# Optimization experiments

Measured on AMD Instinct MI355X. Metric: run time of the kernel, lower is better.

Reference implementation:

```python
"""Two layers of a hybrid streaming encoder trunk (interleaved multi-scale pooling / GLA mixers,
each followed by a SwiGLU FFN and a Gemma-3n-style gated per-layer input embedding), run for
two request groups sharing the same parameters.

Inputs:
  x_prompt   (BATCH, SEQ, D_MODEL)          first SEQ frames of BATCH new streams (positions 0..SEQ-1)
  x_sample   (DEC_BATCH, DEC_SEQ, D_MODEL)  next DEC_SEQ frames of DEC_BATCH running streams
  state_pool (N_POOL_LAYERS, DEC_BATCH, POOL_HIST, D_MODEL)  last 15 normalised input rows of each pooling layer
  state_gla  (N_GLA_LAYERS, DEC_BATCH, GLA_HEADS, GLA_DK, GLA_DV)  GLA recurrent matrix state
  p_prompt   (DEPTH, BATCH, SEQ, PLE_DIM), p_sample (DEPTH, DEC_BATCH, DEC_SEQ, PLE_DIM)  per-layer inputs
  followed by the weights.
Output tuple:
  (y_prompt          (BATCH, SEQ, D_MODEL),
   y_sample          (DEC_BATCH, DEC_SEQ, D_MODEL),
   pool_state_prompt (N_POOL_LAYERS, BATCH, POOL_HIST, D_MODEL),
   pool_state_sample (N_POOL_LAYERS, DEC_BATCH, POOL_HIST, D_MODEL),
   gla_state_prompt  (N_GLA_LAYERS, BATCH, GLA_HEADS, GLA_DK, GLA_DV),
   gla_state_sample  (N_GLA_LAYERS, DEC_BATCH, GLA_HEADS, GLA_DK, GLA_DV))
"""
import jax, jax.numpy as jnp
from jax import lax

D_MODEL = 1024
BATCH = 4
SEQ = 4096
DEPTH = 2
DEC_BATCH = 16
DEC_SEQ = 16
PAST_LEN = 2048

CHUNK = 64
N_MIXERS = 2
N_POOL_LAYERS = (DEPTH + 1) // 2
N_GLA_LAYERS = DEPTH // 2
POOL_WINDOWS = (2, 4, 8, 16)
N_POOL_GROUPS = len(POOL_WINDOWS)
POOL_GROUP = D_MODEL // N_POOL_GROUPS
POOL_HIST = max(POOL_WINDOWS) - 1
GLA_HEADS = 4
GLA_KEY_DIM = D_MODEL // 2
GLA_VAL_DIM = D_MODEL
GLA_DK = GLA_KEY_DIM // GLA_HEADS
GLA_DV = GLA_VAL_DIM // GLA_HEADS
GLA_GATE_RANK = 16
GLA_GATE_NORMALIZER = 16.0
GLA_IN = 2 * GLA_KEY_DIM + 2 * GLA_VAL_DIM + GLA_GATE_RANK
D_FF = -(-8 * D_MODEL // (3 * 256)) * 256
PLE_DIM = 256
EPS = 1e-6


def rmsnorm(x, g):
    xf = x.astype(jnp.float32)
    y = xf * lax.rsqrt(jnp.mean(xf * xf, axis=-1, keepdims=True) + EPS)
    return (y * g.astype(jnp.float32)).astype(x.dtype)


def pool_mixer(xn, hist, start, w_pool, b_pool, scale):
    """Causal multi-scale pooling: per channel group, trailing mean over w frames minus the frame.
    xn (B,T,D); hist (B,POOL_HIST,D) preceding normalised rows; start = absolute position of xn[:,0]."""
    B, T, D = xn.shape
    full = jnp.concatenate([hist.astype(xn.dtype), xn], axis=1).astype(jnp.float32)
    csum = jnp.concatenate([jnp.zeros((B, 1, D), jnp.float32), jnp.cumsum(full, axis=1)], axis=1)
    pos = start + jnp.arange(T)
    diffs = []
    for gi, w in enumerate(POOL_WINDOWS):
        sl = slice(gi * POOL_GROUP, (gi + 1) * POOL_GROUP)
        hi = csum[:, POOL_HIST + 1:, sl]
        lo = csum[:, POOL_HIST + 1 - w:POOL_HIST + 1 - w + T, sl]
        cnt = jnp.minimum(w, pos + 1).astype(jnp.float32)
        diffs.append((hi - lo) / cnt[None, :, None] - full[:, POOL_HIST:, sl])
    d = jnp.stack(diffs, axis=2)
    y = jnp.einsum('btgc,gcd->btgd', d, w_pool.astype(jnp.float32)).reshape(B, T, D)
    y = (y + b_pool.astype(jnp.float32)) * scale.astype(jnp.float32)
    return y.astype(xn.dtype), full[:, -POOL_HIST:].astype(xn.dtype)


def gla_recurrence(q, k, v, log_a, s0):
    """Per-token GLA: S_t = diag(a_t) S_{t-1} + k_t v_t^T, o_t = q_t^T S_t, in blocks of CHUNK.
    q,k,log_a (B,T,H,DK); v (B,T,H,DV); s0 (B,H,DK,DV). Returns o (B,T,H,DV), S_T."""
    B, T = q.shape[:2]
    L = min(CHUNK, T)
    nb = T // L
    mask = jnp.tril(jnp.ones((L, L), dtype=bool))

    def to_blocks(t):
        return t.reshape(B, nb, L, *t.shape[2:]).swapaxes(0, 1)

    def step(S, xs):
        qb, kb, vb, gb = xs
        b = jnp.cumsum(gb, axis=1)
        q_dec = qb * jnp.exp(b)
        k_inv = kb * jnp.exp(-b)
        scores = jnp.where(mask, jnp.einsum('blhk,bmhk->bhlm', q_dec, k_inv), 0.0)
        o = jnp.einsum('bhlm,bmhv->blhv', scores, vb) + jnp.einsum('blhk,bhkv->blhv', q_dec, S)
        b_last = b[:, -1]
        k_end = kb * jnp.exp(b_last[:, None] - b)
        S_new = jnp.exp(b_last)[..., None] * S + jnp.einsum('blhk,blhv->bhkv', k_end, vb)
        return S_new, o

    S_fin, o = lax.scan(step, s0, (to_blocks(q), to_blocks(k), to_blocks(v), to_blocks(log_a)))
    return o.swapaxes(0, 1).reshape(B, T, GLA_HEADS, GLA_DV), S_fin


def gla_mixer(xn, s0, w_in, w_gate_up, b_gate, norm_w, w_out):
    B, T, _ = xn.shape
    proj = xn @ w_in
    q, k, v, g, gr = jnp.split(proj, [GLA_KEY_DIM, 2 * GLA_KEY_DIM, 2 * GLA_KEY_DIM + GLA_VAL_DIM,
                                      2 * GLA_KEY_DIM + 2 * GLA_VAL_DIM], axis=-1)
    log_a = jax.nn.log_sigmoid((gr @ w_gate_up + b_gate).astype(jnp.float32)) / GLA_GATE_NORMALIZER
    hk = (B, T, GLA_HEADS, GLA_DK)
    qh = q.astype(jnp.float32).reshape(hk) * (GLA_DK ** -0.5)
    kh = k.astype(jnp.float32).reshape(hk)
    vh = v.astype(jnp.float32).reshape(B, T, GLA_HEADS, GLA_DV)
    o, S = gla_recurrence(qh, kh, vh, log_a.reshape(hk), s0.astype(jnp.float32))
    o = o * lax.rsqrt(jnp.mean(o * o, axis=-1, keepdims=True) + EPS) * norm_w.astype(jnp.float32)
    o = o.reshape(B, T, GLA_VAL_DIM) * jax.nn.silu(g.astype(jnp.float32))
    return (o.astype(xn.dtype) @ w_out).astype(xn.dtype), S


def swiglu(xn, w_gate, w_up, w_down):
    return (jax.nn.silu(xn @ w_gate) * (xn @ w_up)) @ w_down


def trunk(x, p, pool_hist, gla_s0, start, norm_mix, norm_ffn, norm_ple, norm_final,
          w_pool, b_pool, pool_scale, w_gla_in, w_gla_gate_up, b_gla_gate, gla_norm, w_gla_out,
          w_ffn_gate, w_ffn_up, w_ffn_down, w_ple_proj, w_ple_gate):
    h = x
    pool_states, gla_states = [], []
    for i in range(DEPTH):
        j = i // N_MIXERS
        xn = rmsnorm(h, norm_mix[i])
        if i % N_MIXERS == 0:
            out, st = pool_mixer(xn, pool_hist[j], start, w_pool[j], b_pool[j], pool_scale[j])
            pool_states.append(st)
        else:
            out, st = gla_mixer(xn, gla_s0[j], w_gla_in[j], w_gla_gate_up[j], b_gla_gate[j],
                                gla_norm[j], w_gla_out[j])
            gla_states.append(st)
        h = h + out
        h = h + swiglu(rmsnorm(h, norm_ffn[i]), w_ffn_gate[i], w_ffn_up[i], w_ffn_down[i])
        gate = jax.nn.sigmoid(rmsnorm(h, norm_ple[i]) @ w_ple_gate[i])
        h = h + gate * (p[i].astype(h.dtype) @ w_ple_proj[i])
    return rmsnorm(h, norm_final), jnp.stack(pool_states), jnp.stack(gla_states)


def setup_inputs(seed: int = 0) -> dict:
    key = jax.random.key(seed)
    ks = jax.random.split(key, 32)
    f32 = jnp.float32

    def nrm(k, shape, scale=1.0):
        return jax.random.normal(k, shape, f32) * scale

    def gain(k, shape):
        return 1.0 + 0.05 * jax.random.normal(k, shape, f32)

    return {
        "x_prompt": nrm(ks[0], (BATCH, SEQ, D_MODEL)),
        "x_sample": nrm(ks[1], (DEC_BATCH, DEC_SEQ, D_MODEL)),
        "state_pool": nrm(ks[2], (N_POOL_LAYERS, DEC_BATCH, POOL_HIST, D_MODEL)),
        "state_gla": nrm(ks[3], (N_GLA_LAYERS, DEC_BATCH, GLA_HEADS, GLA_DK, GLA_DV), 0.5),
        "p_prompt": nrm(ks[4], (DEPTH, BATCH, SEQ, PLE_DIM)),
        "p_sample": nrm(ks[5], (DEPTH, DEC_BATCH, DEC_SEQ, PLE_DIM)),
        "norm_mix": gain(ks[6], (DEPTH, D_MODEL)),
        "norm_ffn": gain(ks[7], (DEPTH, D_MODEL)),
        "norm_ple": gain(ks[8], (DEPTH, D_MODEL)),
        "norm_final": gain(ks[9], (D_MODEL,)),
        "w_pool": nrm(ks[10], (N_POOL_LAYERS, N_POOL_GROUPS, POOL_GROUP, POOL_GROUP), POOL_GROUP ** -0.5),
        "b_pool": nrm(ks[11], (N_POOL_LAYERS, D_MODEL), 0.02),
        "pool_scale": 0.5 + 0.05 * jax.random.normal(ks[12], (N_POOL_LAYERS, D_MODEL), f32),
        "w_gla_in": nrm(ks[13], (N_GLA_LAYERS, D_MODEL, GLA_IN), D_MODEL ** -0.5),
        "w_gla_gate_up": nrm(ks[14], (N_GLA_LAYERS, GLA_GATE_RANK, GLA_KEY_DIM), GLA_GATE_RANK ** -0.5),
        "b_gla_gate": nrm(ks[15], (N_GLA_LAYERS, GLA_KEY_DIM), 0.1),
        "gla_norm": gain(ks[16], (N_GLA_LAYERS, GLA_DV)),
        "w_gla_out": nrm(ks[17], (N_GLA_LAYERS, GLA_VAL_DIM, D_MODEL), GLA_VAL_DIM ** -0.5),
        "w_ffn_gate": nrm(ks[18], (DEPTH, D_MODEL, D_FF), D_MODEL ** -0.5),
        "w_ffn_up": nrm(ks[19], (DEPTH, D_MODEL, D_FF), D_MODEL ** -0.5),
        "w_ffn_down": nrm(ks[20], (DEPTH, D_FF, D_MODEL), D_FF ** -0.5),
        "w_ple_proj": nrm(ks[21], (DEPTH, PLE_DIM, D_MODEL), PLE_DIM ** -0.5),
        "w_ple_gate": nrm(ks[22], (DEPTH, D_MODEL, D_MODEL), D_MODEL ** -0.5),
    }


def reference(x_prompt, x_sample, state_pool, state_gla, p_prompt, p_sample,
              norm_mix, norm_ffn, norm_ple, norm_final, w_pool, b_pool, pool_scale,
              w_gla_in, w_gla_gate_up, b_gla_gate, gla_norm, w_gla_out,
              w_ffn_gate, w_ffn_up, w_ffn_down, w_ple_proj, w_ple_gate):
    weights = (norm_mix, norm_ffn, norm_ple, norm_final, w_pool, b_pool, pool_scale,
               w_gla_in, w_gla_gate_up, b_gla_gate, gla_norm, w_gla_out,
               w_ffn_gate, w_ffn_up, w_ffn_down, w_ple_proj, w_ple_gate)
    b = x_prompt.shape[0]
    pool_hist0 = jnp.zeros((N_POOL_LAYERS, b, POOL_HIST, D_MODEL), x_prompt.dtype)
    gla_s00 = jnp.zeros((N_GLA_LAYERS, b, GLA_HEADS, GLA_DK, GLA_DV), jnp.float32)
    y_prompt, pool_state_prompt, gla_state_prompt = trunk(
        x_prompt, p_prompt, pool_hist0, gla_s00, 0, *weights)
    y_sample, pool_state_sample, gla_state_sample = trunk(
        x_sample, p_sample, state_pool, state_gla, PAST_LEN, *weights)
    return (y_prompt, y_sample, pool_state_prompt, pool_state_sample, gla_state_prompt, gla_state_sample)
```

## Files before the change

### kernel.hip

```cpp
#include <hip/hip_runtime.h>
#include <hip/hip_cooperative_groups.h>
#include <cstdio>
namespace cg = cooperative_groups;

#define LAS __attribute__((address_space(3)))
typedef unsigned short bf16_t;
typedef short bf16x8 __attribute__((ext_vector_type(8)));
typedef float f32x4 __attribute__((ext_vector_type(4)));
typedef float f32x2 __attribute__((ext_vector_type(2)));
typedef unsigned u32x4 __attribute__((ext_vector_type(4)));
typedef unsigned u32x2 __attribute__((ext_vector_type(2)));

constexpr int D = 1024, MP_ROWS = 16384, MS_ROWS = 256, M = MP_ROWS + MS_ROWS, SEQ = 4096, DFF = 2816, PLE = 256;
constexpr int GIN = 3088, DK = 128, DV = 256, NH = 4, KEYD = 512;
constexpr int MPAD = M + 64;
constexpr int NITEM = 1024 + 64;
constexpr float EPS = 1e-6f;
constexpr int NT = 512;
constexpr int LDS_MAIN = 131072;
constexpr int LDS_BYTES = LDS_MAIN + 16;
#ifndef PHMASK
#define PHMASK 0xFFFF
#endif
#define EN(n) (((PHMASK) >> (n)) & 1)
// ... 346 lines not shown
                const int r = EPI_ROW(u, ai, m); const float ri = rinv_of(ris[ai][m]);
                f32x4 o[2];
#pragma unroll
                for (int n = 0; n < 2; ++n) { const f32x4 gt = acc[ai][0][m][n] * ri, up = acc[ai][1][m][n] * ri;
#pragma unroll
                    for (int j = 0; j < 4; ++j) o[n][j] = siluf_(gt[j]) * up[j]; }
                *(u32x4*)(act + (size_t)r * DFF + u.pn * 128 + wc * 32 + 8 * fq) = pack8(o[0], o[1]); }
    }
};
struct EpiBf {
    bf16_t* O; int ldc;
    static constexpr bool HAS_SSQ = false; float* ssq;
    __device__ __forceinline__ float apply8(int r, int c, const f32x4 a0, const f32x4 a1) const { *(u32x4*)(O + (size_t)r * ldc + c) = pack8(a0, a1); return 0.f; }
    __device__ __forceinline__ void operator()(const AccT& acc, const pg8::Unit& u, int wr, int wc, int fr, int fq) const {
        asm volatile("" : "+v"(fr), "+v"(fq), "+s"(wr), "+s"(wc));
#pragma unroll
        for (int ai = 0; ai < 2; ++ai)
#pragma unroll
            for (int m = 0; m < 4; ++m) { const int r = EPI_ROW(u, ai, m);
#pragma unroll
                for (int bj = 0; bj < 2; ++bj) { const int c = EPI_COL(u, bj); *(u32x4*)(O + (size_t)r * ldc + c) = pack8(acc[ai][bj][m][0], acc[ai][bj][m][1]); } }
    }
};
struct EpiQKG {
    bf16_t* q; bf16_t* k; bf16_t* g; const float* ssq_in;
    static constexpr bool HAS_SSQ = false; float* ssq;
    __device__ __forceinline__ float apply8(int r, int c, const f32x4 a0, const f32x4 a1) const {
        bf16_t* base; int ldc, cc; float sc = 1.0f;
        if (c < 512) { base = q; ldc = KEYD; cc = c; sc = 0.08838834764831845f; } else if (c < 1024) { base = k; ldc = KEYD; cc = c - 512; } else { base = g; ldc = D; cc = c - 1024; }
        const float ri = rinv_of(ssq_in[r]) * sc; *(u32x4*)(base + (size_t)r * ldc + cc) = pack8(a0 * ri, a1 * ri); return 0.f; }
    __device__ __forceinline__ void operator()(const AccT& acc, const pg8::Unit& u, int wr, int wc, int fr, int fq) const {
        asm volatile("" : "+v"(fr), "+v"(fq), "+s"(wr), "+s"(wc));
        bf16_t* base; int ldc, ct; float sc = 1.0f;
        if (u.pn < 2) { base = q; ldc = KEYD; ct = u.pn; sc = 0.08838834764831845f; } else if (u.pn < 4) { base = k; ldc = KEYD; ct = u.pn - 2; } else { base = g; ldc = D; ct = u.pn - 4; }
        float ris[2][4];
#pragma unroll
        for (int ai = 0; ai < 2; ++ai)
#pragma unroll
            for (int m = 0; m < 4; ++m) ris[ai][m] = ssq_in[EPI_ROW(u, ai, m)];
#pragma unroll
        for (int ai = 0; ai < 2; ++ai)
#pragma unroll
            for (int m = 0; m < 4; ++m) { const int r = EPI_ROW(u, ai, m); const float ri = rinv_of(ris[ai][m]) * sc;
#pragma unroll
                for (int bj = 0; bj < 2; ++bj) { const int c = ct * 256 + bj * 128 + wc * 32 + 8 * fq;
                    *(u32x4*)(base + (size_t)r * ldc + c) = pack8(acc[ai][bj][m][0] * ri, acc[ai][bj][m][1] * ri); } }
    }
};
struct EpiVT {
    bf16_t* vT; const float* ssq_in;
    static constexpr bool HAS_SSQ = false; float* ssq;
    __device__ __forceinline__ float apply8(int r, int c, const f32x4 a0, const f32x4 a1) const {
        const float ri = rinv_of(ssq_in[r]); const u32x4 w = pack8(a0 * ri, a1 * ri); bf16_t* p = vT + (size_t)c * MPAD + r;
        p[0] = (bf16_t)(w.x & 0xffffu); p[MPAD] = (bf16_t)(w.x >> 16); p[2 * (size_t)MPAD] = (bf16_t)(w.y & 0xffffu); p[3 * (size_t)MPAD] = (bf16_t)(w.y >> 16);
        p[4 * (size_t)MPAD] = (bf16_t)(w.z & 0xffffu); p[5 * (size_t)MPAD] = (bf16_t)(w.z >> 16); p[6 * (size_t)MPAD] = (bf16_t)(w.w & 0xffffu); p[7 * (size_t)MPAD] = (bf16_t)(w.w >> 16); return 0.f; }
    __device__ __forceinline__ void operator()(const AccT& acc, const pg8::Unit& u, int wr, int wc, int fr, int fq) const {
        asm volatile("" : "+v"(fr), "+v"(fq), "+s"(wr), "+s"(wc));
        f32x4 rs[2][2];
#pragma unroll
        for (int bj = 0; bj < 2; ++bj) { const int c = EPI_COL(u, bj); const f32x4 s0 = *(const f32x4*)(ssq_in + c), s1 = *(const f32x4*)(ssq_in + c + 4);
#pragma unroll
            for (int j = 0; j < 4; ++j) { rs[bj][0][j] = rinv_of(s0[j]); rs[bj][1][j] = rinv_of(s1[j]); } }
#pragma unroll
        for (int ai = 0; ai < 2; ++ai)
#pragma unroll
            for (int m = 0; m < 4; ++m) { const int r = EPI_ROW(u, ai, m);
#pragma unroll
                for (int bj = 0; bj < 2; ++bj) { const int c = EPI_COL(u, bj);
                    *(u32x4*)(vT + (size_t)r * MPAD + c) = pack8(acc[ai][bj][m][0] * rs[bj][0], acc[ai][bj][m][1] * rs[bj][1]); } }
    }
};


template <class Epi>
__device__ __forceinline__ void small_gemm(unsigned char* lds, const bf16_t* A, int lda, const bf16_t* Bt, int ldb, int K, int ncol_tiles, int a_grp_off, const Epi& E, int first = -1, int stride = 0) {
    int tid = threadIdx.x; asm volatile("" : "+v"(tid));
    const int wid = tid >> 6, lane = tid & 63, fr = lane & 15, fq = lane >> 4;
    float* part = (float*)lds;
    const int kw = K >> 3, ksteps = kw >> 5;
    if (first < 0) { first = blockIdx.x; stride = gridDim.x; }
    for (int tile = first; tile < 8 * ncol_tiles; tile += stride) {
        const int rt = tile & 7, ct = tile >> 3, r0 = MP_ROWS + 32 * rt, c0 = 32 * ct;
        const bf16_t* ap = A + (size_t)(r0 + fr) * lda + (c0 >> 8) * a_grp_off + wid * kw + 8 * fq;
        const bf16_t* bp = Bt + (size_t)(c0 + fr) * ldb + wid * kw + 8 * fq;
        f32x4 acc[2][2];
#pragma unroll
        for (int i = 0; i < 2; ++i)
#pragma unroll
            for (int j = 0; j < 2; ++j) acc[i][j] = (f32x4){0.f, 0.f, 0.f, 0.f};
        for (int s0 = 0; s0 < ksteps; s0 += 4) {
            bf16x8 a0[4], a1[4], b0[4], b1[4];
#pragma unroll
            for (int j = 0; j < 4; ++j) if (s0 + j < ksteps) { const int s = s0 + j;
                a0[j] = *(const bf16x8*)(ap + 32 * s); a1[j] = *(const bf16x8*)(ap + (size_t)16 * lda + 32 * s);
                b0[j] = *(const bf16x8*)(bp + 32 * s); b1[j] = *(const bf16x8*)(bp + (size_t)16 * ldb + 32 * s); }
#pragma unroll
            for (int j = 0; j < 4; ++j) if (s0 + j < ksteps) {
                acc[0][0] = __builtin_amdgcn_mfma_f32_16x16x32_bf16(b0[j], a0[j], acc[0][0], 0, 0, 0); acc[0][1] = __builtin_amdgcn_mfma_f32_16x16x32_bf16(b1[j], a0[j], acc[0][1], 0, 0, 0);
                acc[1][0] = __builtin_amdgcn_mfma_f32_16x16x32_bf16(b0[j], a1[j], acc[1][0], 0, 0, 0); acc[1][1] = __builtin_amdgcn_mfma_f32_16x16x32_bf16(b1[j], a1[j], acc[1][1], 0, 0, 0); } }
#pragma unroll
        for (int i = 0; i < 2; ++i)
#pragma unroll
            for (int j = 0; j < 2; ++j) *(f32x4*)(part + (wid * 32 + 16 * i + fr) * 36 + 16 * j + 4 * fq) = acc[i][j];
        __syncthreads();
        if (tid < 128) { const int row = tid >> 2, oct = tid & 3; f32x4 v0 = (f32x4){0.f, 0.f, 0.f, 0.f}, v1 = v0;
#pragma unroll
            for (int w = 0; w < 8; ++w) { v0 += *(const f32x4*)(part + (w * 32 + row) * 36 + 8 * oct); v1 += *(const f32x4*)(part + (w * 32 + row) * 36 + 8 * oct + 4); }
            float sq = E.apply8(r0 + row, c0 + 8 * oct, v0, v1);
            if (Epi::HAS_SSQ) { sq += __shfl_xor(sq, 1); sq += __shfl_xor(sq, 2); if (oct == 0) atomicAdd(E.ssq + r0 + row, sq); } }
        __syncthreads();
    }
}

__device__ __forceinline__ void transpose_tile(const float* src, int ldsrc, int k0, int n0, bf16_t* dst, int ldd, const float* gain, int rowmode, float* T) {
    const int tid = threadIdx.x;
    { const int kk = tid >> 4, n4 = (tid & 15) * 4; const float* gp = gain ? gain : src;
        const f32x4 v0 = *(const f32x4*)(src + (size_t)(k0 + kk) * ldsrc + n0 + n4), v1 = *(const f32x4*)(src + (size_t)(k0 + kk + 32) * ldsrc + n0 + n4);
        float g0 = gp[k0 + kk], g1 = gp[k0 + kk + 32]; if (!gain) { g0 = 1.0f; g1 = 1.0f; }
#pragma unroll
        for (int j = 0; j < 4; ++j) { T[(n4 + j) * 65 + kk] = v0[j] * g0; T[(n4 + j) * 65 + kk + 32] = v1[j] * g1; } }
    __syncthreads();
    { const int n = tid >> 3, k8 = (tid & 7) * 8; const float* tp = T + n * 65 + k8; u32x4 w;
        w.x = cvt_pk_bf16(tp[0], tp[1]); w.y = cvt_pk_bf16(tp[2], tp[3]); w.z = cvt_pk_bf16(tp[4], tp[5]); w.w = cvt_pk_bf16(tp[6], tp[7]);
        const int nn = n0 + n; int row;
        if (rowmode == 1) row = (nn >> 7) * 256 + (nn & 127);
        else if (rowmode == 2) row = (nn >> 7) * 256 + 128 + (nn & 127);
        else if (rowmode == 3) row = nn < 1024 ? nn : (nn < 2048 ? nn + 1024 : nn - 1024);
        else row = nn;
        *(u32x4*)(dst + (size_t)row * ldd + k0 + k8) = w; }
    __syncthreads();
}

__device__ __forceinline__ void weight_tile(const Params& P, int t, float* T) {
    unsigned char* ws = P.ws;
    {
        int j = t; const float* src; int ldsrc, nkt, nnt; bf16_t* dst; int ldd; const float* gain = nullptr; int rowmode = 0;
        if (j < 64) { const int gi = j >> 4; j &= 15; src = P.in[10] + (size_t)gi * 65536; ldsrc = 256; nkt = 4; nnt = 4; dst = (bf16_t*)(ws + O_WP) + (size_t)gi * 65536; ldd = 256; }
        else if ((j -= 64) < 2816) { const int q = j / 704; j %= 704; const int layer = q >> 1, up = q & 1; src = P.in[up ? 19 : 18] + (size_t)layer * 1024 * 2816; ldsrc = 2816; nkt = 16; nnt = 44;
            dst = (bf16_t*)(ws + O_WGU) + (size_t)layer * 5632 * 1024; ldd = 1024; gain = P.in[7] + layer * 1024; rowmode = 1 + up; }
        else if ((j -= 2816) < 1408) { const int layer = j / 704; j %= 704; src = P.in[20] + (size_t)layer * 2816 * 1024; ldsrc = 1024; nkt = 44; nnt = 16; dst = (bf16_t*)(ws + O_WD) + (size_t)layer * 1024 * 2816; ldd = 2816; }
        else if ((j -= 1408) < 512) { const int layer = j >> 8; j &= 255; src = P.in[22] + (size_t)layer * 1024 * 1024; ldsrc = 1024; nkt = 16; nnt = 16; dst = (bf16_t*)(ws + O_WPG) + (size_t)layer * 1024 * 1024; ldd = 1024; gain = P.in[8] + layer * 1024; }
        else if ((j -= 512) < 128) { const int layer = j >> 6; j &= 63; src = P.in[21] + (size_t)layer * 256 * 1024; ldsrc = 1024; nkt = 4; nnt = 16; dst = (bf16_t*)(ws + O_WPP) + (size_t)layer * 1024 * 256; ldd = 256; }
        else if ((j -= 128) < 768) { src = P.in[13]; ldsrc = GIN; nkt = 16; nnt = 48; dst = (bf16_t*)(ws + O_WIN); ldd = 1024; gain = P.in[6] + 1024; rowmode = 3; }
        else { j -= 768; src = P.in[17]; ldsrc = 1024; nkt = 16; nnt = 16; dst = (bf16_t*)(ws + O_WO); ldd = 1024; }
        const int kt = j / nnt, ntile = j % nnt; (void)nkt;
        transpose_tile(src, ldsrc, kt * 64, ntile * 64, dst, ldd, gain, rowmode, T);
    }
}
constexpr int N_EARLY = 3264, N_DEFER = 2688;
__device__ __forceinline__ int early_tile(int k) { if (k < 1472) return k; k -= 1472; if (k < 704) return 2880 + k; k -= 704; if (k < 256) return 4288 + k; k -= 256; if (k < 64) return 4800 + k; k -= 64; return 4928 + k; }
__device__ __forceinline__ int defer_tile(int k) { if (k < 1408) return 1472 + k; k -= 1408; if (k < 704) return 3584 + k; k -= 704; if (k < 256) return 4544 + k; k -= 256; if (k < 64) return 4864 + k; k -= 64; return 5696 + k; }
__device__ __forceinline__ void prep_weights(const Params& P, float* T) {
    unsigned char* ws = P.ws;
    for (int k = blockIdx.x; k < N_EARLY; k += gridDim.x) weight_tile(P, early_tile(k), T);
    if (gridDim.x != 256) for (int k = blockIdx.x; k < N_DEFER; k += gridDim.x) weight_tile(P, defer_tile(k), T);
    for (int i = blockIdx.x * NT + threadIdx.x; i < 16 * 1024; i += gridDim.x * NT) { const int n = i >> 10, k = i & 1023;
        const float v = P.in[13][(size_t)k * GIN + 3072 + n] * P.in[6][1024 + k]; ((bf16_t*)(ws + O_WGR))[i] = (bf16_t)(cvt_pk_bf16(v, 0.f) & 0xffffu); }
    for (int i = blockIdx.x * NT + threadIdx.x; i < 6 * M; i += gridDim.x * NT) ((float*)(ws + O_SSQ))[i] = 0.f;
}

__device__ __forceinline__ void convert_p(const Params& P, int layer, bf16_t* dst) {
    const f32x4* pp = (const f32x4*)(P.in[4] + (size_t)layer * MP_ROWS * PLE); const f32x4* ps = (const f32x4*)(P.in[5] + (size_t)layer * MS_ROWS * PLE);
    constexpr int n4 = M * PLE / 4, np4 = MP_ROWS * PLE / 4;
    const int stride = gridDim.x * NT;
    for (int i0 = blockIdx.x * NT + threadIdx.x; i0 < n4; i0 += 8 * stride) {
        f32x4 v[8];
#pragma unroll
        for (int j = 0; j < 8; ++j) { int i = i0 + j * stride; i = i < n4 ? i : n4 - 1; const f32x4* src = i < np4 ? pp + i : ps + (i - np4); v[j] = *src; }
#pragma unroll
        for (int j = 0; j < 8; ++j) { const int i = i0 + j * stride; if (i < n4) { u32x2 w; w.x = cvt_pk_bf16(v[j][0], v[j][1]); w.y = cvt_pk_bf16(v[j][2], v[j][3]); ((u32x2*)dst)[i] = w; } }
    }
}

template <int W> __device__ __forceinline__ void pool_diffs_w(const Params& P, float* lf) {
    const int tid = threadIdx.x, wid = tid >> 6, lane = tid & 63;
    bf16_t* Dm = (bf16_t*)(P.ws + O_DM);
    float* wsum = lf;
    float* rinv = lf + 128;
    for (int it = blockIdx.x; it < 256 + 16; it += gridDim.x) {
        const bool smp = it >= 256; const int s = smp ? it - 256 : it >> 6, t0 = smp ? 0 : (it & 63) * 64, ngrp = smp ? 2 : 5;
        const int ch = tid * 2; constexpr float iw = 1.0f / (float)W; const f32x2 gn = *(const f32x2*)(P.in[6] + ch);
        float r0[16], r1[16], run0 = 0.f, run1 = 0.f;
#pragma unroll
        for (int i = 0; i < 16; ++i) { r0[i] = 0.f; r1[i] = 0.f; }
        f32x2 xv[16], xn[16];
#define POOL_LOAD(dst, g_) do { _Pragma("unroll") for (int i = 0; i < 16; ++i) { const int rel = (g_) * 16 + i - 16, t = t0 + rel; \
                const float* src_ = smp ? (rel >= 0 ? P.in[1] + (size_t)(s * 16 + rel) * D : P.in[2] + (size_t)(s * 15 + (rel + 15 > 0 ? rel + 15 : 0)) * D) : P.in[0] + (size_t)(s * SEQ + (t > 0 ? t : 0)) * D; \
                f32x2 v = *(const f32x2*)(src_ + ch);                       \
                const bool ok_ = smp ? (rel >= -15) : (t >= 0); if (!ok_) v = (f32x2){0.f, 0.f}; \
                dst[i] = v; } } while (0)
        POOL_LOAD(xv, 0);
        for (int grp = 0; grp < ngrp; ++grp) {
            if (grp + 1 < ngrp) POOL_LOAD(xn, grp + 1);
            float q8[8], q4[4], q2[2], q1;
#pragma unroll
            for (int j = 0; j < 8; ++j) { const float e = xv[2 * j].x * xv[2 * j].x + xv[2 * j].y * xv[2 * j].y, o = xv[2 * j + 1].x * xv[2 * j + 1].x + xv[2 * j + 1].y * xv[2 * j + 1].y;
                const bool hi = lane & 1; q8[j] = (hi ? o : e) + __shfl_xor(hi ? e : o, 1); }
#pragma unroll
            for (int j = 0; j < 4; ++j) { const bool hi = lane & 2; q4[j] = (hi ? q8[2 * j + 1] : q8[2 * j]) + __shfl_xor(hi ? q8[2 * j] : q8[2 * j + 1], 2); }
#pragma unroll
            for (int j = 0; j < 2; ++j) { const bool hi = lane & 4; q2[j] = (hi ? q4[2 * j + 1] : q4[2 * j]) + __shfl_xor(hi ? q4[2 * j] : q4[2 * j + 1], 4); }
            { const bool hi = lane & 8; q1 = (hi ? q2[1] : q2[0]) + __shfl_xor(hi ? q2[0] : q2[1], 8); }
            q1 += __shfl_xor(q1, 16); q1 += __shfl_xor(q1, 32);
            if (lane < 16) wsum[wid * 16 + lane] = q1;
            __syncthreads();
            if (tid < 16) { float tot = 0.f;
#pragma unroll
                for (int w8 = 0; w8 < 8; ++w8) tot += wsum[w8 * 16 + tid];
                rinv[tid] = rinv_of(tot); }
            __syncthreads();
#pragma unroll
            for (int i = 0; i < 16; ++i) { const int rel = grp * 16 + i - 16, t = t0 + rel;
                float a0, a1;
                if (smp && rel < 0) { a0 = xv[i].x; a1 = xv[i].y; } else { const float ri = rinv[i]; a0 = xv[i].x * ri * gn.x; a1 = xv[i].y * ri * gn.y; }
                run0 += a0 - r0[(i - W) & 15]; run1 += a1 - r1[(i - W) & 15];
                r0[i] = a0; r1[i] = a1;
                if (rel >= 0) {
                    const float s0 = run0, s1 = run1;
                    const float ic = (smp || t + 1 >= W) ? iw : 1.0f / (float)(t + 1);
                    const float d0 = s0 * ic - a0, d1 = s1 * ic - a1;
                    const size_t grow = smp ? (size_t)MP_ROWS + s * 16 + rel : (size_t)s * SEQ + t;
                    *(unsigned*)(Dm + grow * D + ch) = cvt_pk_bf16(d0, d1);
                    if (smp) { if (rel >= 1) *(f32x2*)(P.out + OUT_PSS + (size_t)(s * 15 + rel - 1) * D + ch) = (f32x2){a0, a1}; }
                    else if (t >= SEQ - 15) *(f32x2*)(P.out + OUT_PSP + (size_t)(s * 15 + t - (SEQ - 15)) * D + ch) = (f32x2){a0, a1};
                } }
#pragma unroll
            for (int i = 0; i < 16; ++i) xv[i] = xn[i];
        }
#undef POOL_LOAD
        __syncthreads();
    }
}
__device__ __forceinline__ void pool_diffs(const Params& P, float* lf) {
    const int g = __builtin_amdgcn_readfirstlane(threadIdx.x >> 7);
    if (g == 0) pool_diffs_w<2>(P, lf); else if (g == 1) pool_diffs_w<4>(P, lf); else if (g == 2) pool_diffs_w<8>(P, lf); else pool_diffs_w<16>(P, lf);
}

__device__ __forceinline__ void gr_pass(const bf16_t* hb, const bf16_t* WgrT, const float* ssq_in, float* gr) {
    const int lane = threadIdx.x & 63, wid = threadIdx.x >> 6, fr = lane & 15, fq = lane >> 4;
    for (int gidx = blockIdx.x * 8 + wid; gidx < M / 16; gidx += gridDim.x * 8) {
        const int r0 = gidx * 16; f32x4 acc = (f32x4){0.f, 0.f, 0.f, 0.f};
        const bf16_t* ap = hb + (size_t)(r0 + fr) * D + 8 * fq; const bf16_t* bp = WgrT + (size_t)fr * D + 8 * fq;
#pragma unroll 8
        for (int s = 0; s < 32; ++s) { const bf16x8 a = *(const bf16x8*)(ap + 32 * s), b = *(const bf16x8*)(bp + 32 * s); acc = __builtin_amdgcn_mfma_f32_16x16x32_bf16(a, b, acc, 0, 0, 0); }
#pragma unroll
        for (int j = 0; j < 4; ++j) { const int r = r0 + 4 * fq + j; gr[(size_t)r * 16 + fr] = acc[j] * rinv_of(ssq_in[r]); }
    }
}

struct Item { int row0, L, h, j; };
__device__ __forceinline__ Item decode_item(int it) { Item I; if (it < 1024) { const int b = it >> 8; I.h = (it >> 6) & 3; I.row0 = b * SEQ + (it & 63) * 64; I.L = 64; } else { const int j = it - 1024; I.h = j & 3; I.row0 = MP_ROWS + (j >> 2) * 16; I.L = 16; } I.j = it; return I; }

constexpr int L_GRS = 0;
constexpr int L_BSH = 4096;
constexpr int L_QT = 36864;
constexpr int L_KT = 38912;
constexpr int L_QD = 38912;
constexpr int L_KIN = 56320;
constexpr int L_PSH = 73728;
constexpr int L_SSQ = 82944;

__device__ __forceinline__ void compute_b(const Params& P, const Item& I, unsigned char* lds) {
    const int tid = threadIdx.x; float* grs = (float*)(lds + L_GRS); float* bsh = (float*)(lds + L_BSH); float* qt = (float*)(lds + L_QT);
    const float* gr = (const float*)(P.ws + O_GR);
    if (tid < 256) { const int t = tid >> 2, tc = t < I.L ? t : I.L - 1; f32x4 v = *(const f32x4*)(gr + (size_t)(I.row0 + tc) * 16 + (tid & 3) * 4); if (t >= I.L) v = (f32x4){0.f, 0.f, 0.f, 0.f}; *(f32x4*)(grs + tid * 4) = v; }
    const int dk = tid & 127, tq = tid >> 7;
    float wc[16];
#pragma unroll
    for (int r = 0; r < 16; ++r) wc[r] = P.in[14][r * KEYD + I.h * DK + dk];
    const float bias = P.in[15][I.h * DK + dk];
    __syncthreads();
    float bl[16]; float run = 0.f;
#pragma unroll
    for (int i = 0; i < 16; ++i) { const int t = tq * 16 + i; float a = bias;
#pragma unroll
        for (int r = 0; r < 16; ++r) a += grs[t * 16 + r] * wc[r];
        const float ls = fminf(a, 0.f) - __logf(1.0f + __expf(-fabsf(a)));
        run += (t < I.L) ? ls * (1.0f / 16.0f) : 0.f; bl[i] = run; }
    qt[tq * 128 + dk] = run;
    __syncthreads();
    float off = 0.f;
#pragma unroll
    for (int q = 0; q < 3; ++q) if (q < tq) off += qt[q * 128 + dk];
#pragma unroll
    for (int i = 0; i < 16; ++i) bsh[(tq * 16 + i) * 128 + dk] = bl[i] + off;
    __syncthreads();
}

__device__ __forceinline__ void gla_g1(const Params& P, unsigned char* lds) {
    const int tid = threadIdx.x, wid = tid >> 6, lane = tid & 63, fr = lane & 15, fq = lane >> 4;
    const bf16_t* kg = (const bf16_t*)(P.ws + O_K); const bf16_t* vT = (const bf16_t*)(P.ws + O_VT);
    bf16_t* KVT = (bf16_t*)(P.ws + O_KVT); float* dec = (float*)(P.ws + O_DEC);
    const float* bsh = (const float*)(lds + L_BSH); bf16_t* kT = (bf16_t*)(lds + L_KT);
    for (int it = blockIdx.x; it < NITEM; it += gridDim.x) {
        const Item I = decode_item(it);
        compute_b(P, I, lds);
        { const int dk = tid & 127, tq = tid >> 7; const float blast = bsh[63 * 128 + dk]; float ke[16];
            bf16_t kraw[16];
#pragma unroll
            for (int i = 0; i < 16; ++i) { const int t = tq * 16 + i, tc = t < I.L ? t : I.L - 1; kraw[i] = kg[(size_t)(I.row0 + tc) * KEYD + I.h * DK + dk]; }
#pragma unroll
            for (int i = 0; i < 16; ++i) { const int t = tq * 16 + i; const float kv = bf1(kraw[i]) * __expf(blast - bsh[t * 128 + dk]); ke[i] = t < I.L ? kv : 0.f; }
            u32x4 w0, w1; w0.x = cvt_pk_bf16(ke[0], ke[1]); w0.y = cvt_pk_bf16(ke[2], ke[3]); w0.z = cvt_pk_bf16(ke[4], ke[5]); w0.w = cvt_pk_bf16(ke[6], ke[7]);
            w1.x = cvt_pk_bf16(ke[8], ke[9]); w1.y = cvt_pk_bf16(ke[10], ke[11]); w1.z = cvt_pk_bf16(ke[12], ke[13]); w1.w = cvt_pk_bf16(ke[14], ke[15]);
            *(u32x4*)(kT + dk * 72 + tq * 16) = w0; *(u32x4*)(kT + dk * 72 + tq * 16 + 8) = w1;
            if (tq == 0) dec[(size_t)it * 128 + dk] = __expf(blast); }
        __syncthreads();
        f32x4 acc[8][2];
#pragma unroll
        for (int mt = 0; mt < 8; ++mt) { acc[mt][0] = (f32x4){0.f, 0.f, 0.f, 0.f}; acc[mt][1] = (f32x4){0.f, 0.f, 0.f, 0.f}; }
#pragma unroll
        for (int s = 0; s < 2; ++s) { const int t8 = 32 * s + 8 * fq;
            if (32 * s < I.L) {
                bf16x8 bfr[2];
#pragma unroll
                for (int nt = 0; nt < 2; ++nt) { const int tc = t8 < I.L ? t8 : 0; bfr[nt] = *(const bf16x8*)(vT + (size_t)(I.h * DV + 32 * wid + 16 * nt + fr) * MPAD + I.row0 + tc); if (t8 >= I.L) bfr[nt] = (bf16x8){0, 0, 0, 0, 0, 0, 0, 0}; }
#pragma unroll
                for (int mt = 0; mt < 8; ++mt) { const bf16x8 a = *(const bf16x8*)(kT + (16 * mt + fr) * 72 + t8);
                    acc[mt][0] = __builtin_amdgcn_mfma_f32_16x16x32_bf16(a, bfr[0], acc[mt][0], 0, 0, 0); acc[mt][1] = __builtin_amdgcn_mfma_f32_16x16x32_bf16(a, bfr[1], acc[mt][1], 0, 0, 0); } } }
        if (it < 1024) {
#pragma unroll
            for (int mt = 0; mt < 8; ++mt)
#pragma unroll
                for (int nt = 0; nt < 2; ++nt) { u32x2 w; w.x = cvt_pk_bf16(acc[mt][nt][0], acc[mt][nt][1]); w.y = cvt_pk_bf16(acc[mt][nt][2], acc[mt][nt][3]);
                    *(u32x2*)(KVT + ((size_t)it * 256 + 32 * wid + 16 * nt + fr) * 128 + 16 * mt + 4 * fq) = w; }
        } else {
            const int j = it - 1024; const float* s0 = P.in[3] + (size_t)j * DK * DV; float* fin = P.out + OUT_GSS + (size_t)j * DK * DV;
#pragma unroll
            for (int mt = 0; mt < 8; ++mt) { const int dk0 = 16 * mt + 4 * fq;
                f32x4 dd;
#pragma unroll
                for (int r = 0; r < 4; ++r) dd[r] = __expf(bsh[63 * 128 + dk0 + r]);
#pragma unroll
                for (int nt = 0; nt < 2; ++nt) { const int dv = 32 * wid + 16 * nt + fr; f32x4 sv;
#pragma unroll
                    for (int r = 0; r < 4; ++r) sv[r] = s0[(size_t)(dk0 + r) * DV + dv];
                    u32x2 w; w.x = cvt_pk_bf16(sv[0], sv[1]); w.y = cvt_pk_bf16(sv[2], sv[3]);
                    *(u32x2*)(KVT + ((size_t)it * 256 + dv) * 128 + dk0) = w;
#pragma unroll
                    for (int r = 0; r < 4; ++r) fin[(size_t)(dk0 + r) * DV + dv] = dd[r] * sv[r] + acc[mt][nt][r]; } }
        }
        __syncthreads();
    }
}

__device__ __forceinline__ void gla_g2(const Params& P, unsigned char* lds) {
    const int tid = threadIdx.x; bf16_t* KVT = (bf16_t*)(P.ws + O_KVT); const float* dec = (const float*)(P.ws + O_DEC); float* tile = (float*)lds;
    const int dvl = tid >> 5, dk4 = (tid & 31) * 4, odk = tid >> 2, odv4 = (tid & 3) * 4;
    for (int u = blockIdx.x; u < 256; u += gridDim.x) {
        const int bh = u >> 4, dvb = u & 15, dv = dvb * 16 + dvl; f32x4 S = (f32x4){0.f, 0.f, 0.f, 0.f};
        for (int cb = 0; cb < 8; ++cb) {
            u32x2 kv[8]; f32x4 d[8];
#pragma unroll
            for (int j = 0; j < 8; ++j) { const int it = bh * 64 + cb * 8 + j; kv[j] = *(const u32x2*)(KVT + ((size_t)it * 256 + dv) * 128 + dk4); d[j] = *(const f32x4*)(dec + (size_t)it * 128 + dk4); }
#pragma unroll
            for (int j = 0; j < 8; ++j) { const int it = bh * 64 + cb * 8 + j; u32x2 w; w.x = cvt_pk_bf16(S[0], S[1]); w.y = cvt_pk_bf16(S[2], S[3]);
                *(u32x2*)(KVT + ((size_t)it * 256 + dv) * 128 + dk4) = w;
                S[0] = d[j][0] * S[0] + bf_lo(kv[j].x); S[1] = d[j][1] * S[1] + bf_hi(kv[j].x); S[2] = d[j][2] * S[2] + bf_lo(kv[j].y); S[3] = d[j][3] * S[3] + bf_hi(kv[j].y); }
        }
        __syncthreads();
#pragma unroll
        for (int i = 0; i < 4; ++i) tile[(dk4 + i) * 17 + dvl] = S[i];
        __syncthreads();
        { f32x4 o; o[0] = tile[odk * 17 + odv4]; o[1] = tile[odk * 17 + odv4 + 1]; o[2] = tile[odk * 17 + odv4 + 2]; o[3] = tile[odk * 17 + odv4 + 3];
            *(f32x4*)(P.out + OUT_GSP + ((size_t)bh * 128 + odk) * 256 + dvb * 16 + odv4) = o; }
    }
}

__device__ __forceinline__ void gla_g3(const Params& P, unsigned char* lds) {
    const int tid = threadIdx.x, wid = tid >> 6, lane = tid & 63, fr = lane & 15, fq = lane >> 4;
    const bf16_t* qg = (const bf16_t*)(P.ws + O_Q); const bf16_t* kg = (const bf16_t*)(P.ws + O_K); const bf16_t* gg = (const bf16_t*)(P.ws + O_G);
    const bf16_t* vT = (const bf16_t*)(P.ws + O_VT); const bf16_t* SpT = (const bf16_t*)(P.ws + O_KVT); bf16_t* og = (bf16_t*)(P.ws + O_OG);
    const float* bsh = (const float*)(lds + L_BSH); bf16_t* qd = (bf16_t*)(lds + L_QD); bf16_t* kin = (bf16_t*)(lds + L_KIN); bf16_t* Psh = (bf16_t*)(lds + L_PSH); float* ssh = (float*)(lds + L_SSQ);
    bf16x8 sfp[4][2];
#define G3_LOAD_S(it_) do { _Pragma("unroll") for (int s_ = 0; s_ < 4; ++s_) _Pragma("unroll") for (int nt_ = 0; nt_ < 2; ++nt_) \
        sfp[s_][nt_] = *(const bf16x8*)(SpT + ((size_t)(it_) * 256 + 32 * wid + 16 * nt_ + fr) * 128 + 32 * s_ + 8 * fq); } while (0)
    if ((int)blockIdx.x < NITEM) G3_LOAD_S(blockIdx.x);
    for (int it = blockIdx.x; it < NITEM; it += gridDim.x) {
        const Item I = decode_item(it);
        compute_b(P, I, lds);
#pragma unroll
        for (int p = 0; p < 2; ++p) { const int idx = tid + p * NT, t = idx >> 4, c8 = (idx & 15) * 8; u32x4 qo = (u32x4){0u, 0u, 0u, 0u}, ko = (u32x4){0u, 0u, 0u, 0u};
            const int tcl = t < I.L ? t : I.L - 1; const u32x4 qw = *(const u32x4*)(qg + (size_t)(I.row0 + tcl) * KEYD + I.h * DK + c8), kw = *(const u32x4*)(kg + (size_t)(I.row0 + tcl) * KEYD + I.h * DK + c8);
            if (t < I.L) {
                const f32x4 b0 = *(const f32x4*)(bsh + t * 128 + c8), b1 = *(const f32x4*)(bsh + t * 128 + c8 + 4);
                float e[8], ei[8];
#pragma unroll
                for (int j = 0; j < 4; ++j) { e[j] = __expf(b0[j]); e[4 + j] = __expf(b1[j]); ei[j] = __expf(-b0[j]); ei[4 + j] = __expf(-b1[j]); }
                qo.x = cvt_pk_bf16(bf_lo(qw.x) * e[0], bf_hi(qw.x) * e[1]); qo.y = cvt_pk_bf16(bf_lo(qw.y) * e[2], bf_hi(qw.y) * e[3]); qo.z = cvt_pk_bf16(bf_lo(qw.z) * e[4], bf_hi(qw.z) * e[5]); qo.w = cvt_pk_bf16(bf_lo(qw.w) * e[6], bf_hi(qw.w) * e[7]);
                ko.x = cvt_pk_bf16(bf_lo(kw.x) * ei[0], bf_hi(kw.x) * ei[1]); ko.y = cvt_pk_bf16(bf_lo(kw.y) * ei[2], bf_hi(kw.y) * ei[3]); ko.z = cvt_pk_bf16(bf_lo(kw.z) * ei[4], bf_hi(kw.z) * ei[5]); ko.w = cvt_pk_bf16(bf_lo(kw.w) * ei[6], bf_hi(kw.w) * ei[7]); }
            *(u32x4*)(qd + t * 136 + c8) = qo; *(u32x4*)(kin + t * 136 + c8) = ko; }
        __syncthreads();
        { const int lt = wid >> 1;
#pragma unroll
            for (int q = 0; q < 2; ++q) { const int mt = 2 * (wid & 1) + q; f32x4 a4 = (f32x4){0.f, 0.f, 0.f, 0.f};
                if (mt <= lt) {
#pragma unroll
                    for (int s = 0; s < 4; ++s) { const bf16x8 a = *(const bf16x8*)(qd + (16 * lt + fr) * 136 + 32 * s + 8 * fq), b = *(const bf16x8*)(kin + (16 * mt + fr) * 136 + 32 * s + 8 * fq);
                        a4 = __builtin_amdgcn_mfma_f32_16x16x32_bf16(a, b, a4, 0, 0, 0); } }
                const int mcol = 16 * mt + fr;
#pragma unroll
                for (int j = 0; j < 4; ++j) { const int l = 16 * lt + 4 * fq + j; const float pv = (mcol <= l) ? a4[j] : 0.f; Psh[l * 72 + mcol] = (bf16_t)(cvt_pk_bf16(pv, 0.f) & 0xffffu); } } }
        __syncthreads();
        f32x4 acc[2][4];
#pragma unroll
        for (int nt = 0; nt < 2; ++nt)
#pragma unroll
            for (int lt = 0; lt < 4; ++lt) acc[nt][lt] = (f32x4){0.f, 0.f, 0.f, 0.f};
#pragma unroll
        for (int s = 0; s < 2; ++s) { const int t8 = 32 * s + 8 * fq;
            if (32 * s < I.L) {
                bf16x8 vf[2];
#pragma unroll
                for (int nt = 0; nt < 2; ++nt) { const int tc = t8 < I.L ? t8 : 0; vf[nt] = *(const bf16x8*)(vT + (size_t)(I.h * DV + 32 * wid + 16 * nt + fr) * MPAD + I.row0 + tc); if (t8 >= I.L) vf[nt] = (bf16x8){0, 0, 0, 0, 0, 0, 0, 0}; }
#pragma unroll
                for (int lt = 0; lt < 4; ++lt) { const bf16x8 pf = *(const bf16x8*)(Psh + (16 * lt + fr) * 72 + t8);
                    acc[0][lt] = __builtin_amdgcn_mfma_f32_16x16x32_bf16(vf[0], pf, acc[0][lt], 0, 0, 0); acc[1][lt] = __builtin_amdgcn_mfma_f32_16x16x32_bf16(vf[1], pf, acc[1][lt], 0, 0, 0); } } }
#pragma unroll
        for (int s = 0; s < 4; ++s) { const int k8 = 32 * s + 8 * fq;
#pragma unroll
            for (int lt = 0; lt < 4; ++lt) { const bf16x8 qf = *(const bf16x8*)(qd + (16 * lt + fr) * 136 + k8);
                acc[0][lt] = __builtin_amdgcn_mfma_f32_16x16x32_bf16(sfp[s][0], qf, acc[0][lt], 0, 0, 0); acc[1][lt] = __builtin_amdgcn_mfma_f32_16x16x32_bf16(sfp[s][1], qf, acc[1][lt], 0, 0, 0); } }
        if (it + (int)gridDim.x < NITEM) G3_LOAD_S(it + gridDim.x);
#pragma unroll
        for (int lt = 0; lt < 4; ++lt) { float ss = 0.f;
#pragma unroll
            for (int nt = 0; nt < 2; ++nt) ss += (acc[nt][lt][0] * acc[nt][lt][0] + acc[nt][lt][1] * acc[nt][lt][1]) + (acc[nt][lt][2] * acc[nt][lt][2] + acc[nt][lt][3] * acc[nt][lt][3]);
            ss += __shfl_xor(ss, 16); ss += __shfl_xor(ss, 32);
            if (fq == 0) ssh[wid * 64 + 16 * lt + fr] = ss; }
        u32x2 gwp[4][2];
#pragma unroll
        for (int lt = 0; lt < 4; ++lt)
#pragma unroll
            for (int nt = 0; nt < 2; ++nt) { const int l = 16 * lt + fr, lc = l < I.L ? l : I.L - 1;
                gwp[lt][nt] = *(const u32x2*)(gg + (size_t)(I.row0 + lc) * D + I.h * DV + 32 * wid + 16 * nt + 4 * fq); }
        __syncthreads();
#pragma unroll
        for (int lt = 0; lt < 4; ++lt) { const int l = 16 * lt + fr;
            if (l < I.L) { float tot = 0.f;
#pragma unroll
                for (int w8 = 0; w8 < 8; ++w8) tot += ssh[w8 * 64 + l];
                const float ro = rsqrtf(tot * (1.0f / 256.0f) + EPS);
#pragma unroll
                for (int nt = 0; nt < 2; ++nt) { const int dvh = 32 * wid + 16 * nt + 4 * fq; const size_t off = (size_t)(I.row0 + l) * D + I.h * DV + dvh;
                    const u32x2 gw = gwp[lt][nt]; const f32x4 nw = *(const f32x4*)(P.in[16] + dvh);
                    const float o0 = acc[nt][lt][0] * ro * nw[0] * siluf_(bf_lo(gw.x)), o1 = acc[nt][lt][1] * ro * nw[1] * siluf_(bf_hi(gw.x));
                    const float o2 = acc[nt][lt][2] * ro * nw[2] * siluf_(bf_lo(gw.y)), o3 = acc[nt][lt][3] * ro * nw[3] * siluf_(bf_hi(gw.y));
                    u32x2 w; w.x = cvt_pk_bf16(o0, o1); w.y = cvt_pk_bf16(o2, o3); *(u32x2*)(og + off) = w; } } }
        __syncthreads();
    }
}

__device__ __forceinline__ void final_norm(const Params& P, float* dst, int row_lo) {
    float* h = P.out + OUT_Y; const float* ssq = (const float*)(P.ws + O_SSQ) + 5 * M; const float* nf = P.in[9];
    constexpr int n4 = M * D / 4; const int stride = gridDim.x * NT;
    for (int i0 = row_lo * (D / 4) + blockIdx.x * NT + threadIdx.x; i0 < n4; i0 += 4 * stride) {
        f32x4 v[4];
#pragma unroll
        for (int j = 0; j < 4; ++j) { const int i = i0 + j * stride; v[j] = (f32x4){0.f, 0.f, 0.f, 0.f}; if (i < n4) v[j] = ((const f32x4*)h)[i]; }
#pragma unroll
        for (int j = 0; j < 4; ++j) { const int i = i0 + j * stride; if (i < n4) { const int r = i >> 8, c4 = (i & 255) * 4; const float ri = rinv_of(ssq[r]); const f32x4 g = *(const f32x4*)(nf + c4); ((f32x4*)dst)[i] = v[j] * ri * g; } }
    }
}
__device__ __forceinline__ void fused_final_tile(const Params& P, int pm, int pn, unsigned* cnt, unsigned char* lds_f) {
    const int tid = threadIdx.x;
    asm volatile("s_waitcnt vmcnt(0)" ::: "memory");
    __syncthreads();
    if (tid == 0) {
        __hip_atomic_fetch_add(cnt + 16 * pm, 1u, __ATOMIC_RELAXED, __HIP_MEMORY_SCOPE_AGENT);
        unsigned sp = 0;
        while (__hip_atomic_load(cnt + 16 * pm, __ATOMIC_RELAXED, __HIP_MEMORY_SCOPE_AGENT) < 4u) { __builtin_amdgcn_s_sleep(2); if (++sp > (1u << 22)) break; }
    }
    __syncthreads();
    float* h = P.out + OUT_Y; float* ssq = (float*)(P.ws + O_SSQ) + 5 * M; const float* nf = P.in[9];
    float* rs = (float*)lds_f;
    if (tid < 256) rs[tid] = rinv_of(__hip_atomic_load(ssq + pm * 256 + tid, __ATOMIC_RELAXED, __HIP_MEMORY_SCOPE_AGENT));
    __syncthreads();
    const int c4 = (tid & 63) * 4; const f32x4 g = *(const f32x4*)(nf + pn * 256 + c4);
    for (int i0 = 0; i0 < 32; i0 += 8) {
        f32x4 v[8];
#pragma unroll
        for (int j = 0; j < 8; ++j) { const int row = (i0 + j) * 8 + (tid >> 6); v[j] = *(const f32x4*)(h + (size_t)(pm * 256 + row) * D + pn * 256 + c4); }
#pragma unroll
        for (int j = 0; j < 8; ++j) { const int row = (i0 + j) * 8 + (tid >> 6); *(f32x4*)(h + (size_t)(pm * 256 + row) * D + pn * 256 + c4) = v[j] * rs[row] * g; } }
    __syncthreads();
}

__device__ __forceinline__ void fused_final_sample(const Params& P, int rt, int ct, unsigned* cnt) {
    const int tid = threadIdx.x;
    asm volatile("s_waitcnt vmcnt(0)" ::: "memory");
    __syncthreads();
    if (tid == 0) {
        __hip_atomic_fetch_add(cnt + 16 * rt, 1u, __ATOMIC_RELAXED, __HIP_MEMORY_SCOPE_AGENT);
        unsigned sp = 0;
        while (__hip_atomic_load(cnt + 16 * rt, __ATOMIC_RELAXED, __HIP_MEMORY_SCOPE_AGENT) < 32u) { __builtin_amdgcn_s_sleep(2); if (++sp > (1u << 22)) break; }
    }
    __syncthreads();
    if (tid < 256) { float* h = P.out + OUT_Y; float* ssq = (float*)(P.ws + O_SSQ) + 5 * M; const float* nf = P.in[9];
        const int r = MP_ROWS + 32 * rt + (tid >> 3), c = 32 * ct + (tid & 7) * 4;
        const float ri = rinv_of(__hip_atomic_load(ssq + r, __ATOMIC_RELAXED, __HIP_MEMORY_SCOPE_AGENT));
        float* hp = h + (size_t)r * D + c; f32x4 v = *(const f32x4*)hp; const f32x4 g = *(const f32x4*)(nf + c); *(f32x4*)hp = v * ri * g; }
}

__global__ void __launch_bounds__(NT, 2) fwd_kernel(Params P) {
    extern __shared__ __attribute__((aligned(16))) unsigned char lds[];
    cg::grid_group grid = cg::this_grid();
    LAS unsigned char* ldsl = (LAS unsigned char*)lds;
    unsigned char* ws = P.ws;
    const int G = gridDim.x, bx = blockIdx.x;
    float* h = P.out + OUT_Y;
    bf16_t* hbA = (bf16_t*)(ws + O_HBA); bf16_t* hbB = (bf16_t*)(ws + O_HBB);
    float* ssq = (float*)(ws + O_SSQ);
    bf16_t* act = (bf16_t*)(ws + O_ACT); bf16_t* pp = (bf16_t*)(ws + O_PP);
    const int lo = P.ph_lo, hi = (gridDim.x == 256 && P.ph_hi == 14) ? 13 : P.ph_hi;
#define STAGGER() do { const int ns_ = (bx >> 3) & 3; for (int i_ = 0; i_ < ns_; ++i_) __builtin_amdgcn_s_sleep(31); } while (0)
    if (threadIdx.x < 4) ((unsigned*)(lds + LDS_MAIN))[threadIdx.x] = 0u;
    __syncthreads();
    const XcdBarrier xbar = xcd_barrier_post((unsigned*)(ws + O_BAR), (volatile LAS unsigned*)(ldsl + LDS_MAIN));
// ... 102 lines not shown
```

Before: 1.292 ms.

## Move sample GLA state update into g2 with coalesced LDS-transposed loads/stores

The decode-state finalisation (loading initial GLA state, writing its bf16 copy, and computing the final sample state) moves out of the chunk-KV stage into the g2 scan stage. It now runs as 1024 small tiles that use an LDS transpose, so global reads and writes are coalesced instead of strided column accesses. Separately, with a 256-block grid the last 128 early weight tiles go to 16 dedicated blocks to rebalance the prep phase. The cost is extra passes through g2 and the extra barriers they need.

```diff
diff --git a/kernel.hip b/kernel.hip
--- a/kernel.hip
+++ b/kernel.hip
@@ -522,7 +522,11 @@
 __device__ __forceinline__ int defer_tile(int k) { if (k < 1408) return 1472 + k; k -= 1408; if (k < 704) return 3584 + k; k -= 704; if (k < 256) return 4544 + k; k -= 256; if (k < 64) return 4864 + k; k -= 64; return 5696 + k; }
 __device__ __forceinline__ void prep_weights(const Params& P, float* T) {
     unsigned char* ws = P.ws;
-    for (int k = blockIdx.x; k < N_EARLY; k += gridDim.x) weight_tile(P, early_tile(k), T);
+    if (gridDim.x == 256) {
+        if (blockIdx.x < 16) { for (int k = N_EARLY - 128 + blockIdx.x; k < N_EARLY; k += 16) weight_tile(P, early_tile(k), T); }
+        else { for (int k = blockIdx.x - 16; k < N_EARLY - 128; k += 240) weight_tile(P, early_tile(k), T); }
+    } else
+        for (int k = blockIdx.x; k < N_EARLY; k += gridDim.x) weight_tile(P, early_tile(k), T);
     if (gridDim.x != 256) for (int k = blockIdx.x; k < N_DEFER; k += gridDim.x) weight_tile(P, defer_tile(k), T);
     for (int i = blockIdx.x * NT + threadIdx.x; i < 16 * 1024; i += gridDim.x * NT) { const int n = i >> 10, k = i & 1023;
         const float v = P.in[13][(size_t)k * GIN + 3072 + n] * P.in[6][1024 + k]; ((bf16_t*)(ws + O_WGR))[i] = (bf16_t)(cvt_pk_bf16(v, 0.f) & 0xffffu); }
@@ -688,28 +692,11 @@
 #pragma unroll
                 for (int mt = 0; mt < 8; ++mt) { const bf16x8 a = *(const bf16x8*)(kT + (16 * mt + fr) * 72 + t8);
                     acc[mt][0] = __builtin_amdgcn_mfma_f32_16x16x32_bf16(a, bfr[0], acc[mt][0], 0, 0, 0); acc[mt][1] = __builtin_amdgcn_mfma_f32_16x16x32_bf16(a, bfr[1], acc[mt][1], 0, 0, 0); } } }
-        if (it < 1024) {
-#pragma unroll
-            for (int mt = 0; mt < 8; ++mt)
-#pragma unroll
-                for (int nt = 0; nt < 2; ++nt) { u32x2 w; w.x = cvt_pk_bf16(acc[mt][nt][0], acc[mt][nt][1]); w.y = cvt_pk_bf16(acc[mt][nt][2], acc[mt][nt][3]);
-                    *(u32x2*)(KVT + ((size_t)it * 256 + 32 * wid + 16 * nt + fr) * 128 + 16 * mt + 4 * fq) = w; }
-        } else {
-            const int j = it - 1024; const float* s0 = P.in[3] + (size_t)j * DK * DV; float* fin = P.out + OUT_GSS + (size_t)j * DK * DV;
-#pragma unroll
-            for (int mt = 0; mt < 8; ++mt) { const int dk0 = 16 * mt + 4 * fq;
-                f32x4 dd;
-#pragma unroll
-                for (int r = 0; r < 4; ++r) dd[r] = __expf(bsh[63 * 128 + dk0 + r]);
-#pragma unroll
-                for (int nt = 0; nt < 2; ++nt) { const int dv = 32 * wid + 16 * nt + fr; f32x4 sv;
-#pragma unroll
-                    for (int r = 0; r < 4; ++r) sv[r] = s0[(size_t)(dk0 + r) * DV + dv];
-                    u32x2 w; w.x = cvt_pk_bf16(sv[0], sv[1]); w.y = cvt_pk_bf16(sv[2], sv[3]);
-                    *(u32x2*)(KVT + ((size_t)it * 256 + dv) * 128 + dk0) = w;
-#pragma unroll
-                    for (int r = 0; r < 4; ++r) fin[(size_t)(dk0 + r) * DV + dv] = dd[r] * sv[r] + acc[mt][nt][r]; } }
-        }
+#pragma unroll
+        for (int mt = 0; mt < 8; ++mt)
+#pragma unroll
+            for (int nt = 0; nt < 2; ++nt) { u32x2 w; w.x = cvt_pk_bf16(acc[mt][nt][0], acc[mt][nt][1]); w.y = cvt_pk_bf16(acc[mt][nt][2], acc[mt][nt][3]);
+                *(u32x2*)(KVT + ((size_t)it * 256 + 32 * wid + 16 * nt + fr) * 128 + 16 * mt + 4 * fq) = w; }
         __syncthreads();
     }
 }
@@ -734,6 +721,26 @@
         __syncthreads();
         { f32x4 o; o[0] = tile[odk * 17 + odv4]; o[1] = tile[odk * 17 + odv4 + 1]; o[2] = tile[odk * 17 + odv4 + 2]; o[3] = tile[odk * 17 + odv4 + 3];
             *(f32x4*)(P.out + OUT_GSP + ((size_t)bh * 128 + odk) * 256 + dvb * 16 + odv4) = o; }
+    }
+    for (int u = blockIdx.x; u < 1024; u += gridDim.x) {
+        const int j = u >> 4, dvb = u & 15, it = 1024 + j, dv = dvb * 16 + dvl;
+        __syncthreads();
+        { const f32x4 v = *(const f32x4*)(P.in[3] + ((size_t)j * 128 + odk) * 256 + dvb * 16 + odv4);
+#pragma unroll
+            for (int i = 0; i < 4; ++i) tile[odk * 17 + odv4 + i] = v[i]; }
+        __syncthreads();
+        f32x4 s, f;
+#pragma unroll
+        for (int i = 0; i < 4; ++i) s[i] = tile[(dk4 + i) * 17 + dvl];
+        const u32x2 kv = *(const u32x2*)(KVT + ((size_t)it * 256 + dv) * 128 + dk4); const f32x4 d = *(const f32x4*)(dec + (size_t)it * 128 + dk4);
+        { u32x2 w; w.x = cvt_pk_bf16(s[0], s[1]); w.y = cvt_pk_bf16(s[2], s[3]); *(u32x2*)(KVT + ((size_t)it * 256 + dv) * 128 + dk4) = w; }
+        f[0] = d[0] * s[0] + bf_lo(kv.x); f[1] = d[1] * s[1] + bf_hi(kv.x); f[2] = d[2] * s[2] + bf_lo(kv.y); f[3] = d[3] * s[3] + bf_hi(kv.y);
+        __syncthreads();
+#pragma unroll
+        for (int i = 0; i < 4; ++i) tile[(dk4 + i) * 17 + dvl] = f[i];
+        __syncthreads();
+        { f32x4 o; o[0] = tile[odk * 17 + odv4]; o[1] = tile[odk * 17 + odv4 + 1]; o[2] = tile[odk * 17 + odv4 + 2]; o[3] = tile[odk * 17 + odv4 + 3];
+            *(f32x4*)(P.out + OUT_GSS + ((size_t)j * 128 + odk) * 256 + dvb * 16 + odv4) = o; }
     }
 }
 
```

Result: no change. 1.279 ms (-1.0%).
